# Performance work log

Measured on AMD Instinct MI355X. Metric: run time of the kernel, lower is better.

Reference implementation:

```python
import math
import jax
import jax.numpy as jnp
from jax import lax

D_MODEL = 1024
BATCH = 16
SEQ = 2048
DEPTH = 2

CTX_LEN = 256
EPS = 1e-6

HY_WIDTH = 256
HY_SHORT = 3
HY_EMB = 33
HY_BANDS = (HY_EMB - 1) // 2
HY_HIDDEN = 64
HY_DECAY_TARGET = 1e-2
HY_SHORT_DECAY_PCT = 0.3
HY_LONG_DECAY_PCT = 1.5

SSD_HEADS = 8
SSD_HEAD_DIM = 64
SSD_INNER = SSD_HEADS * SSD_HEAD_DIM
SSD_GROUPS = 2
SSD_STATE = 128
SSD_CONV = 3
SSD_CHUNK = 128
SSD_XBC = SSD_INNER + 2 * SSD_GROUPS * SSD_STATE

FN_WIDTH = 256
FN_GROUPS = 4
FN_GROUP_DIM = FN_WIDTH // FN_GROUPS

D_MIX = HY_WIDTH + SSD_INNER + FN_WIDTH

OFF_HY = 0
OFF_Z = OFF_HY + 3 * HY_WIDTH
OFF_XBC = OFF_Z + SSD_INNER
OFF_DT = OFF_XBC + SSD_XBC
OFF_FN = OFF_DT + 2 * SSD_HEADS
D_IN_PROJ = OFF_FN + FN_WIDTH

PEER_HEADS = 8
PEER_TOPK = 16
N_KEYS = 128
N_EXPERTS = N_KEYS * N_KEYS
PEER_QDIM = 256
PEER_HALF = PEER_QDIM // 2
PEER_BLOCK = 128


def rmsnorm(x, g):
    xf = x.astype(jnp.float32)
    y = xf * lax.rsqrt(jnp.mean(xf * xf, axis=-1, keepdims=True) + EPS)
    return y.astype(x.dtype) * g


def modulate(h, shift, scale):
    return h * (1 + scale) + shift


def dwconv(u, w, b):
    k_w, ch = w.shape
    y = lax.conv_general_dilated(u, w.astype(u.dtype)[:, None, :], window_strides=(1,),
                                 padding=[(k_w // 2, k_w // 2)],
                                 dimension_numbers=('NWC', 'WIO', 'NWC'), feature_group_count=ch)
    return y + b


def hyena_filter(seq_len, w1, b1, w2, b2, w3, freq):
    f32 = jnp.float32
    t = jnp.linspace(0.0, 1.0, seq_len, dtype=f32)[:, None]
    w = 2.0 * math.pi * jnp.arange(seq_len, dtype=f32)[:, None] / seq_len
    f = jnp.linspace(1e-4, HY_BANDS - 1, HY_BANDS, dtype=f32)[None, :]
    z = jnp.concatenate([t, jnp.cos(f * w), -jnp.sin(f * w)], axis=-1)
    fr = freq.astype(f32)
    h = jnp.sin(fr * (z @ w1.astype(f32) + b1.astype(f32)))
    h = jnp.sin(fr * (h @ w2.astype(f32) + b2.astype(f32)))
    h = h @ w3.astype(f32)
    max_decay = math.log(HY_DECAY_TARGET) / HY_SHORT_DECAY_PCT
    min_decay = math.log(HY_DECAY_TARGET) / HY_LONG_DECAY_PCT
    deltas = jnp.abs(jnp.linspace(min_decay, max_decay, HY_WIDTH, dtype=f32))
    window = jnp.exp(-t * deltas)
    h_fwd = h[:, :HY_WIDTH] * window
    h_bwd = h[:, HY_WIDTH:] * window
    k = jnp.concatenate([h_fwd, jnp.zeros((1, HY_WIDTH), f32), jnp.flip(h_bwd[1:], axis=0)], axis=0)
    return k * lax.rsqrt(jnp.sum(k * k, axis=0, keepdims=True) + EPS)


def long_conv(u, k, bias):
    seq_len = u.shape[1]
    uf = u.astype(jnp.float32)
    u_hat = jnp.fft.rfft(uf, n=2 * seq_len, axis=1)
    k_hat = jnp.fft.rfft(k, n=2 * seq_len, axis=0)
    y = jnp.fft.irfft(u_hat * k_hat[None], n=2 * seq_len, axis=1)[:, :seq_len]
    return (y + uf * bias.astype(jnp.float32)).astype(u.dtype)


def hyena_mixer(u, conv_w, conv_b, w1, b1, w2, b2, w3, freq, bias):
    u = dwconv(u, conv_w, conv_b)
    v, x1, x2 = jnp.split(u, 3, axis=-1)
    k = hyena_filter(u.shape[1], w1, b1, w2, b2, w3, freq)
    return x1 * long_conv(x2 * v, k, bias)


def fourier_mixer(u):
    b, seq_len, _ = u.shape
    uf = u.astype(jnp.float32).reshape(b, seq_len, FN_GROUPS, FN_GROUP_DIM)
    y = jnp.fft.fft2(uf, axes=(1, 3), norm='ortho').real
    return y.reshape(b, seq_len, FN_WIDTH).astype(u.dtype)


def ssd_scan(x, dt, a, bm, cm, h0, with_output):
    f32 = jnp.float32
    b, seq_len, n_heads, hd = x.shape
    n_groups, n_state = bm.shape[2], bm.shape[3]
    hg = n_heads // n_groups
    q = SSD_CHUNK
    nc = seq_len // q
    xdt = (x.astype(f32) * dt[..., None]).reshape(b, nc, q, n_groups, hg, hd)
    a_cum = jnp.cumsum((dt * a).reshape(b, nc, q, n_groups, hg), axis=2)
    bc = bm.astype(f32).reshape(b, nc, q, n_groups, n_state)
    decay_end = jnp.exp(a_cum[:, :, -1:] - a_cum)
    states = jnp.einsum('bcjgn,bcjgkp->bcgkpn', bc, decay_end[..., None] * xdt)
    chunk_decay = jnp.exp(a_cum[:, :, -1])

    def step(h, inp):
        s, d = inp
        return h * d[..., None, None] + s, h

    h_last, h_in = lax.scan(step, h0, (jnp.moveaxis(states, 1, 0), jnp.moveaxis(chunk_decay, 1, 0)))
    if not with_output:
        return h_last
    h_in = jnp.moveaxis(h_in, 0, 1)
    cc = cm.astype(f32).reshape(b, nc, q, n_groups, n_state)
    lower = jnp.tril(jnp.ones((q, q), dtype=bool))[:, :, None, None]
    seg = a_cum[:, :, :, None] - a_cum[:, :, None, :]
    lmat = jnp.where(lower, jnp.exp(jnp.where(lower, seg, 0.0)), 0.0)
    cb = jnp.einsum('bcign,bcjgn->bcijg', cc, bc)
    y_diag = jnp.einsum('bcijgk,bcjgkp->bcigkp', cb[..., None] * lmat, xdt)
    y_off = jnp.einsum('bcign,bcgkpn->bcigkp', cc, h_in) * jnp.exp(a_cum)[..., None]
    return (y_diag + y_off).reshape(b, seq_len, n_heads, hd), h_last


def gated_group_rmsnorm(y, z, g):
    b, seq_len, _ = y.shape
    yf = (y * jax.nn.silu(z.astype(jnp.float32))).reshape(b, seq_len, SSD_GROUPS, SSD_INNER // SSD_GROUPS)
    yf = yf * lax.rsqrt(jnp.mean(yf * yf, axis=-1, keepdims=True) + EPS)
    return yf.reshape(b, seq_len, SSD_INNER).astype(z.dtype) * g


def ssd_mixer(z, xbc, dt_raw, conv_w, conv_b, dt_bias, a_log, d_skip, norm_g, h0_fwd, h0_bwd, with_output):
    f32 = jnp.float32
    b, seq_len, _ = xbc.shape
    gn = SSD_GROUPS * SSD_STATE
    xbc = jax.nn.silu(dwconv(xbc, conv_w, conv_b))
    x = xbc[..., :SSD_INNER].reshape(b, seq_len, SSD_HEADS, SSD_HEAD_DIM)
    bm = xbc[..., SSD_INNER:SSD_INNER + gn].reshape(b, seq_len, SSD_GROUPS, SSD_STATE)
    cm = xbc[..., SSD_INNER + gn:].reshape(b, seq_len, SSD_GROUPS, SSD_STATE)
    dt = jax.nn.softplus(dt_raw.astype(f32).reshape(b, seq_len, 2, SSD_HEADS) + dt_bias.astype(f32))
    a = -jnp.exp(a_log.astype(f32))
    flip = lambda arr: jnp.flip(arr, axis=1)
    out_f = ssd_scan(x, dt[:, :, 0], a[0], bm, cm, h0_fwd, with_output)
    out_b = ssd_scan(flip(x), flip(dt[:, :, 1]), a[1], flip(bm), flip(cm), h0_bwd, with_output)
    if not with_output:
        return None, out_f, out_b
    y_f, h_f = out_f
    y_b, h_b = out_b
    y = y_f + flip(y_b) + d_skip.astype(f32)[:, None] * x.astype(f32)
    y = gated_group_rmsnorm(y.reshape(b, seq_len, SSD_INNER), z, norm_g)
    return y, h_f, h_b


def peer_ffn(h, wq, k1, k2, u_tab, v_tab):
    f32 = jnp.float32
    b, seq_len, d = h.shape
    n_tok = b * seq_len
    hf = h.reshape(n_tok, d)
    q = (hf @ wq).reshape(n_tok, PEER_HEADS, 2, PEER_HALF).astype(f32)
    s1 = jnp.einsum('thd,nd->thn', q[:, :, 0], k1.astype(f32))
    s2 = jnp.einsum('thd,nd->thn', q[:, :, 1], k2.astype(f32))
    v1, i1 = lax.top_k(s1, PEER_TOPK)
    v2, i2 = lax.top_k(s2, PEER_TOPK)
    cand = (v1[..., :, None] + v2[..., None, :]).reshape(n_tok, PEER_HEADS, PEER_TOPK * PEER_TOPK)
    sc, ci = lax.top_k(cand, PEER_TOPK)
    e1 = jnp.take_along_axis(i1, ci // PEER_TOPK, axis=-1)
    e2 = jnp.take_along_axis(i2, ci % PEER_TOPK, axis=-1)
    idx = (e1 * N_KEYS + e2).reshape(n_tok, PEER_HEADS * PEER_TOPK)
    gates = jax.nn.softmax(sc, axis=-1).reshape(n_tok, PEER_HEADS * PEER_TOPK)
    nb = n_tok // PEER_BLOCK

    def block(args):
        hb, ib, gb = args
        us = jnp.take(u_tab, ib, axis=0)
        act = jax.nn.gelu(jnp.einsum('td,tkd->tk', hb, us).astype(f32)) * gb
        vs = jnp.take(v_tab, ib, axis=0)
        return jnp.einsum('tk,tkd->td', act.astype(hb.dtype), vs)

    out = lax.map(block, (hf.reshape(nb, PEER_BLOCK, d), idx.reshape(nb, PEER_BLOCK, -1),
                          gates.reshape(nb, PEER_BLOCK, -1)))
    return out.reshape(b, seq_len, d).astype(h.dtype)


def trunk_layer(xl, xc, c, c_ctx, p, ctx_out):
    f32 = jnp.float32
    mod_l = (jax.nn.silu(c) @ p['w_ada'] + p['b_ada'])[:, None, :]
    mod_c = jax.nn.silu(c_ctx) @ p['w_ada'] + p['b_ada']
    sh1, sc1, ga1, sh2, sc2, ga2 = jnp.split(mod_l, 6, axis=-1)
    csh1, csc1, cga1, csh2, csc2, cga2 = jnp.split(mod_c, 6, axis=-1)
    pl = modulate(rmsnorm(xl, p['g_norm1']), sh1, sc1) @ p['w_in']
    pc = modulate(rmsnorm(xc, p['g_norm1']), csh1, csc1) @ p['w_in']
    ssd_w = (p['ssd_conv_w'], p['ssd_conv_b'], p['ssd_dt_bias'], p['ssd_a_log'], p['ssd_d'], p['ssd_norm_g'])

    def ssd_cols(proj):
        return proj[..., OFF_Z:OFF_XBC], proj[..., OFF_XBC:OFF_DT], proj[..., OFF_DT:OFF_FN]

    h0 = jnp.zeros((xl.shape[0], SSD_GROUPS, SSD_HEADS // SSD_GROUPS, SSD_HEAD_DIM, SSD_STATE), f32)
    yc_ssd, hc_fwd, hc_bwd = ssd_mixer(*ssd_cols(pc), *ssd_w, h0, h0, ctx_out)
    yl_ssd, _, _ = ssd_mixer(*ssd_cols(pl), *ssd_w, hc_fwd, hc_bwd, True)

    def token_mix(proj, y_ssd):
        y_hy = hyena_mixer(proj[..., OFF_HY:OFF_Z], p['hy_conv_w'], p['hy_conv_b'], p['hf_w1'], p['hf_b1'],
                           p['hf_w2'], p['hf_b2'], p['hf_w3'], p['hf_freq'], p['hy_bias'])
        y_fn = fourier_mixer(proj[..., OFF_FN:D_IN_PROJ])
        return jnp.concatenate([y_hy, y_ssd.astype(y_hy.dtype), y_fn], axis=-1) @ p['w_out']

    def channel_mix(h_in, shift, scale):
        return peer_ffn(modulate(rmsnorm(h_in, p['g_norm2']), shift, scale),
                        p['peer_wq'], p['peer_k1'], p['peer_k2'], p['peer_u'], p['peer_v'])

    xl = xl + ga1 * token_mix(pl, yl_ssd)
    xl = xl + ga2 * channel_mix(xl, sh2, sc2)
    if ctx_out:
        xc = xc + cga1 * token_mix(pc, yc_ssd)
# ... rest of the reference not shown
```

## Files before the change

### kernel.hip

```cpp
#include <hip/hip_runtime.h>
#include <hip/hip_cooperative_groups.h>
#include <cstdio>
namespace cg = cooperative_groups;

#ifndef PH_MASK
#define PH_MASK 0xFFFF
#endif
#ifndef PEER_REPS
#define PEER_REPS 1
#endif
#ifndef EXTRA_SYNCS
#define EXTRA_SYNCS 0
#endif
#ifndef REP_MASK
#define REP_MASK 0
#endif
#ifndef ONE_LAUNCH
#define ONE_LAUNCH 1
#endif

typedef unsigned short u16;
typedef unsigned int u32;
typedef __attribute__((ext_vector_type(8))) short bf16x8;
typedef __attribute__((ext_vector_type(16))) float f32x16;
// ... 73 lines not shown
DI unsigned xb_add(unsigned* p, unsigned v) { return __hip_atomic_fetch_add(p, v, __ATOMIC_RELAXED, __HIP_MEMORY_SCOPE_AGENT); }
DI unsigned xb_xcc_id() { return (unsigned)__builtin_amdgcn_s_getreg((3 << 11) | 20) & 0xFu; }
#define XB_SPIN(cond, bar) do { unsigned _sp = 0; while (cond) { __builtin_amdgcn_s_sleep(1); \
    if ((++_sp & 255u) == 0u) { if (xb_ld(&(bar)[XB_TMO])) break; if (_sp > XB_SPIN_CAP) { atomicAdd(&(bar)[XB_TMO], 1u); break; } } } } while (0)
struct XcdBarrier { unsigned* bar; unsigned x; volatile LAS unsigned* st; };
DI XcdBarrier xcd_barrier_post(unsigned* bar, volatile LAS unsigned* st) {
  XcdBarrier b; b.bar = bar; b.x = xb_xcc_id(); b.st = st;
  if (threadIdx.x == 0) (void)xb_add(&bar[XB_XCNT(b.x)], 1u);
  return b;
}
DI void xcd_barrier_complete(unsigned* bar, unsigned x, unsigned& nloc, unsigned& nx) {
  const unsigned G = gridDim.x * gridDim.y * gridDim.z;
  unsigned sum, cnt, mine, sp = 0u;
  for (;;) {
    sum = 0u; cnt = 0u; mine = 0u;
#pragma unroll
    for (unsigned j = 0; j < 16; ++j) { const unsigned c = xb_ld(&bar[XB_XCNT(j)]); sum += c; cnt += (c > 0u) ? 1u : 0u; mine = (j == x) ? c : mine; }
    if (sum == G) break;
    __builtin_amdgcn_s_sleep(1);
    if ((++sp & 255u) == 0u) { if (xb_ld(&bar[XB_TMO])) break; if (sp > XB_SPIN_CAP) { atomicAdd(&bar[XB_TMO], 1u); break; } }
  }
  nloc = mine > 0u ? mine : 1u; nx = cnt > 0u ? cnt : 1u;
}
DI void xcd_barrier(const XcdBarrier& b) {
  asm volatile("s_waitcnt vmcnt(0)" ::: "memory");
  __syncthreads();
  if (threadIdx.x == 0) {
    unsigned* bar = b.bar;
    __builtin_amdgcn_s_waitcnt(0);
    unsigned nloc = b.st[0], nx = b.st[1];
    if (nloc == 0u) { xcd_barrier_complete(bar, b.x, nloc, nx); b.st[0] = nloc; b.st[1] = nx; }
    const unsigned old = xb_add(&bar[XB_XSUB(b.x)], 1u);
    const unsigned gen = old / nloc;
    if (old + 1u == (gen + 1u) * nloc) {
      __builtin_amdgcn_fence(__ATOMIC_RELEASE, "agent");
      asm volatile("s_waitcnt vmcnt(0)" ::: "memory");
      const unsigned og = xb_add(&bar[XB_TOP], 1u);
      const unsigned tg = og / nx;
      if (og + 1u == (tg + 1u) * nx) xb_add(&bar[XB_TOPGEN], 1u);
      else XB_SPIN(xb_ld(&bar[XB_TOPGEN]) == tg, bar);
      __builtin_amdgcn_fence(__ATOMIC_ACQUIRE, "agent");
      xb_add(&bar[XB_XGEN(b.x)], 1u);
      asm volatile("s_waitcnt vmcnt(0)" ::: "memory");
    } else {
      XB_SPIN(xb_ld(&bar[XB_XGEN(b.x)]) == gen, bar);
      __builtin_amdgcn_fence(__ATOMIC_ACQUIRE, "agent");
      asm volatile("s_waitcnt vmcnt(0)" ::: "memory");
    }
  }
  __syncthreads();
}


template <bool SWAP, class AF, class BF, class EF>
DI void gemm_tile(const AF& af, const BF& bfn, const EF& ef, int m0, int n0, int K, char* smem) {
  u16* As = (u16*)smem;
  u16* Bs = As + 2 * 128 * 40;
  const int tid = TID(), lane = tid & 63, w = tid >> 6;
  const int wm = w >> 1, wn = w & 1, l32 = lane & 31, h = lane >> 5;
  const int lrow = (tid >> 6) * 16 + ((tid >> 5) & 1) * 8 + ((tid >> 2) & 1) * 4 + ((tid >> 3) & 3), lk = (tid & 3) * 8;
  f32x16 acc[2][2];
#pragma unroll
  for (int i = 0; i < 2; ++i)
#pragma unroll
    for (int j = 0; j < 2; ++j)
#pragma unroll
      for (int r = 0; r < 16; ++r) acc[i][j][r] = 0.f;
  u32x4 ra0, ra1, rb0, rb1;
  const int nk = K >> 5;
  ra0 = *(const u32x4*)af(m0 + lrow, lk);
  ra1 = *(const u32x4*)af(m0 + lrow + 64, lk);
  rb0 = *(const u32x4*)bfn(n0 + lrow, lk);
  rb1 = *(const u32x4*)bfn(n0 + lrow + 64, lk);
  *(u32x4*)&As[(lrow) * 40 + lk] = ra0;
  *(u32x4*)&As[(lrow + 64) * 40 + lk] = ra1;
  *(u32x4*)&Bs[(lrow) * 40 + lk] = rb0;
  *(u32x4*)&Bs[(lrow + 64) * 40 + lk] = rb1;
  {
    const int k1 = (nk > 1) ? 32 + lk : lk;
    ra0 = *(const u32x4*)af(m0 + lrow, k1);
    ra1 = *(const u32x4*)af(m0 + lrow + 64, k1);
    rb0 = *(const u32x4*)bfn(n0 + lrow, k1);
    rb1 = *(const u32x4*)bfn(n0 + lrow + 64, k1);
  }
  __syncthreads();
  for (int kt = 0; kt < nk; ++kt) {
    const int cur = kt & 1;
    const u16* Ab = As + cur * 128 * 40;
    const u16* Bb = Bs + cur * 128 * 40;
#pragma unroll
    for (int ks = 0; ks < 2; ++ks) {
      bf16x8 a[2], b[2];
#pragma unroll
      for (int i = 0; i < 2; ++i) {
        a[i] = *(const bf16x8*)&Ab[(wm * 64 + i * 32 + l32) * 40 + ks * 16 + h * 8];
        b[i] = *(const bf16x8*)&Bb[(wn * 64 + i * 32 + l32) * 40 + ks * 16 + h * 8];
      }
#pragma unroll
      for (int i = 0; i < 2; ++i)
#pragma unroll
        for (int j = 0; j < 2; ++j)
          acc[i][j] = SWAP ? __builtin_amdgcn_mfma_f32_32x32x16_bf16(b[j], a[i], acc[i][j], 0, 0, 0)
                           : __builtin_amdgcn_mfma_f32_32x32x16_bf16(a[i], b[j], acc[i][j], 0, 0, 0);
    }
    {
      u16* An = As + (cur ^ 1) * 128 * 40;
      u16* Bn = Bs + (cur ^ 1) * 128 * 40;
      *(u32x4*)&An[(lrow) * 40 + lk] = ra0;
      *(u32x4*)&An[(lrow + 64) * 40 + lk] = ra1;
      *(u32x4*)&Bn[(lrow) * 40 + lk] = rb0;
      *(u32x4*)&Bn[(lrow + 64) * 40 + lk] = rb1;
      const int kn = (kt + 2 < nk) ? kt + 2 : nk - 1;
      const int k0 = kn * 32 + lk;
      ra0 = *(const u32x4*)af(m0 + lrow, k0);
      ra1 = *(const u32x4*)af(m0 + lrow + 64, k0);
      rb0 = *(const u32x4*)bfn(n0 + lrow, k0);
      rb1 = *(const u32x4*)bfn(n0 + lrow + 64, k0);
    }
    __syncthreads();
  }
#pragma unroll
  for (int i = 0; i < 2; ++i)
#pragma unroll
    for (int j = 0; j < 2; ++j)
#pragma unroll
      for (int rg = 0; rg < 4; ++rg) {
        const int m = SWAP ? (m0 + wm * 64 + i * 32 + l32) : (m0 + wm * 64 + i * 32 + rg * 8 + h * 4);
        const int n = SWAP ? (n0 + wn * 64 + j * 32 + rg * 8 + h * 4) : (n0 + wn * 64 + j * 32 + l32);
        ef(m, n, acc[i][j][rg * 4 + 0], acc[i][j][rg * 4 + 1], acc[i][j][rg * 4 + 2], acc[i][j][rg * 4 + 3]);
      }
}

DI float wave_sum(float v) {
#pragma unroll
  for (int o = 32; o >= 1; o >>= 1) v += __shfl_xor(v, o);
  return v;
}
DI float silu_f(float x) { return x / (1.f + __expf(-x)); }
DI float gelu_tanh(float x) {
  const float u = 0.7978845608028654f * (x + 0.044715f * x * x * x);
  return 0.5f * x * (1.f + tanhf(u));
}

DI const float* xrow_ptr(const Params& p, bool from_input, int b, int pos) {
  if (pos < CTXL) return (from_input ? p.in[I_CTX] : WSP(const float, OFF_XC)) + ((size_t)b * CTXL + pos) * D;
  return (from_input ? p.in[I_X] : (const float*)p.out) + ((size_t)b * SEQ + (pos - CTXL)) * D;
}
DI float* xrow_wptr(const Params& p, int b, int pos) {
  if (pos < CTXL) return WSP(float, OFF_XC) + ((size_t)b * CTXL + pos) * D;
  return p.out + ((size_t)b * SEQ + (pos - CTXL)) * D;
}

DI void phase_prologue(const Params& p, int bid, int nblk, char* smem) {
  const int tid = TID();
  const int gtid = bid * NTHR + tid, gn = nblk * NTHR;
  {
    float* scs = (float*)smem;
    for (int it = bid; it < 192; it += nblk) {
      const int l = it / 96, col0 = (it % 96) * 64;
      for (int e = tid; e < 17 * 1024; e += NTHR) {
        const int j = e >> 10, k = e & 1023;
        const float v = (j < 16) ? p.in[I_C][j * 1024 + k] : p.in[I_CCTX][k];
        scs[e] = v / (1.f + expf(-v));
      }
      __syncthreads();
      const int col = tid & 63, kq = tid >> 6;
      float acc[17];
#pragma unroll
      for (int j = 0; j < 17; ++j) acc[j] = 0.f;
      const float* wa = p.in[I_WADA] + (size_t)l * 1024 * 6144 + col0 + col;
      for (int k0 = kq * 256; k0 < kq * 256 + 256; k0 += 8) {
        float wv[8];
#pragma unroll
        for (int kk = 0; kk < 8; ++kk) wv[kk] = wa[(size_t)(k0 + kk) * 6144];
#pragma unroll
        for (int kk = 0; kk < 8; ++kk)
#pragma unroll
          for (int j = 0; j < 17; ++j) acc[j] += scs[j * 1024 + k0 + kk] * wv[kk];
      }
      __syncthreads();
// ... 205 lines not shown
      for (int i = 0; i < 8; ++i) {
        const float yn = x[hh * 8 + i] * rs * g[c0 + i];
        y[i] = yn * (1.f + mod[1024 + c0 + i]) + mod[c0 + i];
      }
      uint4 o = {pack2(y[0], y[1]), pack2(y[2], y[3]), pack2(y[4], y[5]), pack2(y[6], y[7])};
      *(uint4*)&WSP(u16, OFF_ACT)[(size_t)row * 1024 + c0] = o;
    }
  }
}

constexpr float U_SCALE = 64.f, V_SCALE = 4.f;
DI void phase_tables(const Params& p, int l, int bid, int nblk) {
  const int gtid = bid * NTHR + TID(), gn = nblk * NTHR;
  unsigned char* dst = WSP(unsigned char, OFF_XBCA);
  for (int e = gtid; e < 2 * 16384 * 64; e += gn) {
    const int which = e / (16384 * 64), r = e % (16384 * 64);
    const float sc = which ? V_SCALE : U_SCALE;
    const float* src = (which ? p.in[I_PV] : p.in[I_PU]) + (size_t)l * 16384 * 1024 + (size_t)r * 16;
    u32 o[4];
#pragma unroll
    for (int q = 0; q < 4; ++q) {
      const float4 a = *(const float4*)(src + q * 4);
      int v = __builtin_amdgcn_cvt_pk_fp8_f32(a.x * sc, a.y * sc, 0, false);
      v = __builtin_amdgcn_cvt_pk_fp8_f32(a.z * sc, a.w * sc, v, true);
      o[q] = (u32)v;
    }
    uint4 ov = {o[0], o[1], o[2], o[3]};
    *(uint4*)&dst[(size_t)e * 16] = ov;
  }
}

DI void phase_inproj(const Params& p, int l, int bid, int nblk, char* smem) {
  const u16* A = WSP(const u16, OFF_ACT);
  const u16* B = WSP(const u16, OFF_WIN) + (size_t)l * NIN * 1024;
  u16* PHY = WSP(u16, OFF_PHY);
  u16* PZ = WSP(u16, OFF_PZ);
  u16* PXBC = WSP(u16, OFF_PXBC);
  u16* PQT = WSP(u16, OFF_PQT);
  float* DT = WSP(float, OFF_DT);
  auto af = [=](int m, int k) { return A + (size_t)m * 1024 + k; };
  auto bfn = [=](int n, int k) { return B + (size_t)n * 1024 + k; };
  auto efT = [=](int m, int n, float v0, float v1, float v2, float v3) {
    const uint2 o = {pack2(v0, v1), pack2(v2, v3)};
    if (n < 768) *(uint2*)&PHY[(size_t)m * 768 + n] = o;
    else if (n < 1280) *(uint2*)&PZ[(size_t)m * 512 + (n - 768)] = o;
    else if (n < 2304) *(uint2*)&PXBC[(size_t)m * 1024 + (n - 1280)] = o;
    else if (n >= 2816 && n < 2832) { float4 f = {v0, v1, v2, v3}; *(float4*)&DT[(size_t)m * 16 + (n - 2816)] = f; }
  };
  auto efN = [=](int m, int n, float v0, float v1, float v2, float v3) {
    const int b = m / TPB, pos = m % TPB, np = n - 2304;
    uint2 o = {pack2(v0, v1), pack2(v2, v3)};
    *(uint2*)&PQT[((size_t)(b * 512 + np)) * TPB + pos] = o;
  };
  const int ntile = (ROWS / 128) * (NIN / 128);
  const int vb = (nblk % 8 == 0) ? (bid & 7) * (nblk >> 3) + (bid >> 3) : bid;
  for (int t = vb; t < ntile; t += nblk) {
    const int mt = t / (NIN / 128), nt = t % (NIN / 128);
    if (nt >= 18 && nt < 22) gemm_tile<false>(af, bfn, efN, mt * 128, nt * 128, 1024, smem);
    else gemm_tile<true>(af, bfn, efT, mt * 128, nt * 128, 1024, smem);
  }
}

DI void unpack8(const uint4& v, float* f) {
  f[0] = bflo(v.x); f[1] = bfhi(v.x); f[2] = bflo(v.y); f[3] = bfhi(v.y);
  f[4] = bflo(v.z); f[5] = bfhi(v.z); f[6] = bflo(v.w); f[7] = bfhi(v.w);
}
DI void phase_prep(const Params& p, int l, int bid, int nblk, char* smem) {
  const int tid = TID();
  u16* tile = (u16*)smem;
  const u16* PHY = WSP(const u16, OFF_PHY);
  const u16* PXBC = WSP(const u16, OFF_PXBC);
  u16* UT = WSP(u16, OFF_UT);
  u16* X1C = WSP(u16, OFF_X1C);
  u16* XBCA = WSP(u16, OFF_XBCA);
  u16* TX = WSP(u16, OFF_TX);
  const float* hw = p.in[I_HYCW] + l * 3 * 768;
  const float* hb = p.in[I_HYCB] + l * 768;
  const float* sw = p.in[I_SCW] + l * 3 * 1024;
  const float* sb = p.in[I_SCB] + l * 1024;
  const int cg8 = (tid & 31) * 8, pg = tid >> 5;
  for (int it = bid; it < NB * 36 * 6; it += nblk) {
    const int pass = it % 6, bt = it / 6;
    const int b = bt / 36, pt = bt % 36, pos0 = pt * 64;
    const int seg_lo = (pos0 < CTXL) ? 0 : CTXL, seg_hi = (pos0 < CTXL) ? CTXL : TPB;
    const size_t rbase = (size_t)b * TPB;
    const int pfirst = pos0 + pg * 8;
    bool transposed = false;
    if (pass <= 1) {
      if (l == 1 && pos0 < CTXL) continue;
      float cv0[8][8];
#pragma unroll
      for (int sg = 0; sg < 2; ++sg) {
        if (pass == 0 && sg == 1) break;
        const int sgrp = (pass == 0) ? 1 : (sg == 0 ? 0 : 2);
        const int col = sgrp * 256 + cg8;
        float w0[8], w1[8], w2[8], bb[8];
#pragma unroll
        for (int e = 0; e < 8; ++e) { w0[e] = hw[col + e]; w1[e] = hw[768 + col + e]; w2[e] = hw[1536 + col + e]; bb[e] = hb[col + e]; }
        uint4 raw[10];
#pragma unroll
        for (int k = 0; k < 10; ++k) {
          const int pn = pfirst + k - 1;
          raw[k] = (pn >= seg_lo && pn < seg_hi) ? *(const uint4*)&PHY[(rbase + pn) * 768 + col] : make_uint4(0u, 0u, 0u, 0u);
        }
        float xm[8], x0[8], xp[8];
        unpack8(raw[0], xm);
        unpack8(raw[1], x0);
#pragma unroll
        for (int k = 0; k < 8; ++k) {
          unpack8(raw[k + 2], xp);
          float o[8];
#pragma unroll
// ... 222 lines not shown

DI void hyena_item(const Params& p, int l, int it) {
  const int lane = TID() & 63, w = TID() >> 6;
  int c, f, L, posoff, tt0, ntile;
  if (it < 2048) { c = it >> 3; f = l; L = 2048; posoff = CTXL; tt0 = (it & 7) * 256 + w * 64; ntile = 32; }
  else { c = it - 2048; f = 2; L = 256; posoff = 0; tt0 = w * 64; ntile = 4; }
  const u16* R0 = WSP(const u16, OFF_RF) + ((size_t)(f * 256 + c) * 2) * RSTR;
  const u16* R1 = R0 + RSTR;
  const u16* UT = WSP(const u16, OFF_UT);
  const int l16 = lane & 15, kg = lane >> 4;
  f32x4 acc[4];
#pragma unroll
  for (int i = 0; i < 4; ++i) acc[i] = (f32x4){0.f, 0.f, 0.f, 0.f};
  const u16* ub = UT + ((size_t)(c * 16 + l16)) * TPB + posoff + kg * 8;
  const u16* rsel = (l16 & 1) ? (R1 - 1) : R0;
  const int nb = L - (tt0 + l16) + kg * 8;
  for (int s0 = 0; s0 < L; s0 += 32) {
    const bf16x8 bfrag = *(const bf16x8*)(ub + s0);
#pragma unroll
    for (int i = 0; i < 4; ++i) {
      const u32* ap = (const u32*)(rsel + (nb - 16 * i + s0));
      union { u32 u[4]; bf16x8 v; } au;
      au.u[0] = ap[0]; au.u[1] = ap[1]; au.u[2] = ap[2]; au.u[3] = ap[3];
      acc[i] = __builtin_amdgcn_mfma_f32_16x16x32_bf16(au.v, bfrag, acc[i], 0, 0, 0);
    }
  }
  float ssq = 0.f;
  for (int t = 0; t < ntile; ++t) ssq += WSP(const float, OFF_PART)[(size_t)(f * 32 + t) * 256 + c];
  const float scale = rsqrtf(ssq + EPSF);
  const float bias = p.in[I_HYBIAS][l * 256 + c];
  const u16* X1C = WSP(const u16, OFF_X1C);
  u16* YM = WSP(u16, OFF_ACT);
  const int b = l16;
#pragma unroll
  for (int i = 0; i < 4; ++i)
#pragma unroll
    for (int r = 0; r < 4; ++r) {
      const int t = tt0 + 16 * i + kg * 4 + r;
      const size_t row = (size_t)b * TPB + posoff + t;
      const float u = bf2f(UT[((size_t)(c * 16 + b)) * TPB + posoff + t]);
      const float x1 = bf2f(X1C[row * 256 + c]);
      YM[row * 1024 + c] = f2bf(x1 * (scale * acc[i][r] + bias * u));
    }
}

DI void hyena_item_lat(const Params& p, int l, int it) {
  const int lane = TID() & 63, w = TID() >> 6;
  const int c = it >> 2, f = l, L = 2048, posoff = CTXL;
  const int tt0 = (it & 3) * 512 + w * 128;
  const u16* R0 = WSP(const u16, OFF_RF) + ((size_t)(f * 256 + c) * 2) * RSTR;
  const u16* R1 = R0 + RSTR;
  const u16* UT = WSP(const u16, OFF_UT);
  const int l16 = lane & 15, kg = lane >> 4;
  asm volatile("s_waitcnt vmcnt(0)" ::: "memory");
  f32x4 acc[8];
#pragma unroll
  for (int i = 0; i < 8; ++i) acc[i] = (f32x4){0.f, 0.f, 0.f, 0.f};
  const u16* ub = UT + ((size_t)(c * 16 + l16)) * TPB + posoff + kg * 8;
  const u16* rsel = (l16 & 1) ? (R1 - 1) : R0;
  const int nb = L - (tt0 + l16) + kg * 8;
  union AF { u32 u[4]; bf16x8 v; };
  AF a[16];
  bf16x8 bq[8];
#define HY_LOADA(dst, off) { const u32* ap_ = (const u32*)(rsel + (off)); dst.u[0] = ap_[0]; dst.u[1] = ap_[1]; dst.u[2] = ap_[2]; dst.u[3] = ap_[3]; }
#pragma unroll
  for (int i = 0; i < 8; ++i) HY_LOADA(a[i], nb - 16 * i)
#pragma unroll
  for (int v = 1; v < 4; ++v) {
    HY_LOADA(a[(0 - 2 * v) & 15], nb + 32 * v)
    HY_LOADA(a[(1 - 2 * v) & 15], nb - 16 + 32 * v)
  }
#pragma unroll
  for (int v = 0; v < 4; ++v) bq[v] = *(const bf16x8*)(ub + 32 * v);
#pragma unroll 1
  for (int sb = 0; sb < L; sb += 256) {
#pragma unroll
    for (int u = 0; u < 8; ++u) {
      const int s0 = sb + 32 * u;
      const int spf = (s0 + 128 < L) ? s0 + 128 : L - 32;
      HY_LOADA(a[(8 - 2 * u) & 15], nb + spf)
      HY_LOADA(a[(9 - 2 * u) & 15], nb - 16 + spf)
      bq[(u + 4) & 7] = *(const bf16x8*)(ub + spf);
      __builtin_amdgcn_sched_barrier(0);
#pragma unroll
      for (int i = 0; i < 8; ++i) acc[i] = __builtin_amdgcn_mfma_f32_16x16x32_bf16(a[(i - 2 * u) & 15].v, bq[u & 7], acc[i], 0, 0, 0);
      __builtin_amdgcn_sched_barrier(0);
    }
  }
#undef HY_LOADA
  float ssq = 0.f;
  for (int t = 0; t < 32; ++t) ssq += WSP(const float, OFF_PART)[(size_t)(f * 32 + t) * 256 + c];
  const float scale = rsqrtf(ssq + EPSF);
  const float bias = p.in[I_HYBIAS][l * 256 + c];
  const u16* X1C = WSP(const u16, OFF_X1C);
  u16* YM = WSP(u16, OFF_ACT);
  const int b = l16;
#pragma unroll
  for (int i = 0; i < 8; ++i)
#pragma unroll
    for (int r = 0; r < 4; ++r) {
      const int t = tt0 + 16 * i + kg * 4 + r;
      const size_t row = (size_t)b * TPB + posoff + t;
      const float uu = bf2f(UT[((size_t)(c * 16 + b)) * TPB + posoff + t]);
      const float x1 = bf2f(X1C[row * 256 + c]);
      YM[row * 1024 + c] = f2bf(x1 * (scale * acc[i][r] + bias * uu));
    }
}

DI void fnet_item(const Params& p, int it, char* smem) {
  const u16* PQT = WSP(const u16, OFF_PQT);
  u16* YM = WSP(u16, OFF_ACT);
  if (it < 512) {
    const int mt = it >> 5, nt = it & 31;
    const u16* A = WSP(const u16, OFF_DFT);
    auto af = [=](int m, int k) { return A + (size_t)m * 4096 + k; };
    auto bfn = [=](int n, int k) {
      const int b = n >> 8, n2 = n & 255, g = n2 >> 6, kk = n2 & 63, pq = k >> 11, t = k & 2047;
      return PQT + ((size_t)(b * 512 + g * 128 + pq * 64 + kk)) * TPB + CTXL + t;
    };
    auto ef = [=](int m, int n, float v0, float v1, float v2, float v3) {
      const int b = n >> 8, n2 = n & 255;
      const uint2 o = {pack2(v0, v1), pack2(v2, v3)};
      *(uint2*)&YM[((size_t)b * TPB + CTXL + m) * 1024 + 768 + n2] = o;
    };
    gemm_tile<true>(af, bfn, ef, mt * 128, nt * 128, 4096, smem);
  } else {
    const int i2 = it - 512, mt = i2 >> 5, nt = i2 & 31;
    const u16* A = WSP(const u16, OFF_DFTC);
    auto af = [=](int m, int k) { return A + (size_t)m * 512 + k; };
    auto bfn = [=](int n, int k) {
      const int b = n >> 8, n2 = n & 255, g = n2 >> 6, kk = n2 & 63, pq = k >> 8, t = k & 255;
      return PQT + ((size_t)(b * 512 + g * 128 + pq * 64 + kk)) * TPB + t;
    };
    auto ef = [=](int m, int n, float v0, float v1, float v2, float v3) {
      const int b = n >> 8, n2 = n & 255;
      const uint2 o = {pack2(v0, v1), pack2(v2, v3)};
      *(uint2*)&YM[((size_t)b * TPB + m) * 1024 + 768 + n2] = o;
    };
    gemm_tile<true>(af, bfn, ef, mt * 128, nt * 128, 512, smem);
  }
}

DI void phase_mixers(const Params& p, int l, int bid, int nblk, char* smem, int rep = 0) {
  for (int it = bid; it < 256; it += nblk) ssd_item(p, l, it, smem);
  const int nf = (l == 0) ? 576 : 512;
  const int nh = (l == 0) ? 1280 : 1024;
  int* ctr = WSP(int, OFF_CTR) + l + 2 * rep;
  int* sitem = (int*)(smem + LDS_BYTES - 16);
  for (;;) {
    if (TID() == 0) *sitem = atomicAdd(ctr, 1);
    __syncthreads();
    const int it = *sitem;
    __syncthreads();
    if (it >= nf + nh) break;
    if (it < nf) fnet_item(p, it, smem);
    else if (it - nf < 1024) hyena_item_lat(p, l, it - nf);
    else hyena_item(p, l, it - nf + 1024);
  }
}

DI void phase_ssd_combine(const Params& p, int l, int bid, int nblk) {
  const int lane = TID() & 63, w = TID() >> 6;
  const u16* YF = WSP(const u16, OFF_PXBC);
  const u16* YB = YF + (size_t)ROWS * 512;
  const u16* XBCA = WSP(const u16, OFF_XBCA);
  const u16* PZ = WSP(const u16, OFF_PZ);
  u16* YM = WSP(u16, OFF_ACT);
  const float* ng = p.in[I_SNG] + l * 512;
  const int c0 = lane * 8;
  const float dsk = p.in[I_SD][l * 8 + (c0 >> 6)];
  for (int row = bid * 4 + w; row < ROWS; row += nblk * 4) {
    const int pos = row % TPB;
    if (l == 1 && pos < CTXL) continue;
    const uint4 vf = *(const uint4*)(YF + (size_t)row * 512 + c0);
    const uint4 vb = *(const uint4*)(YB + (size_t)row * 512 + c0);
    const uint4 vx = *(const uint4*)(XBCA + (size_t)row * 1024 + c0);
    const uint4 vz = *(const uint4*)(PZ + (size_t)row * 512 + c0);
    const u32 af_[4] = {vf.x, vf.y, vf.z, vf.w}, ab_[4] = {vb.x, vb.y, vb.z, vb.w};
    const u32 ax_[4] = {vx.x, vx.y, vx.z, vx.w}, az_[4] = {vz.x, vz.y, vz.z, vz.w};
    float y[8];
    float ss = 0.f;
#pragma unroll
    for (int i = 0; i < 4; ++i) {
      const float y0 = bflo(af_[i]) + bflo(ab_[i]) + dsk * bflo(ax_[i]);
      const float y1 = bfhi(af_[i]) + bfhi(ab_[i]) + dsk * bfhi(ax_[i]);
      y[2 * i] = y0 * silu_f(bflo(az_[i]));
      y[2 * i + 1] = y1 * silu_f(bfhi(az_[i]));
      ss += y[2 * i] * y[2 * i] + y[2 * i + 1] * y[2 * i + 1];
    }
#pragma unroll
    for (int o = 16; o >= 1; o >>= 1) ss += __shfl_xor(ss, o);
    const float rs = rsqrtf(ss * (1.f / 256.f) + EPSF);
    float o8[8];
#pragma unroll
    for (int i = 0; i < 8; ++i) o8[i] = y[i] * rs * ng[c0 + i];
    uint4 o = {pack2(o8[0], o8[1]), pack2(o8[2], o8[3]), pack2(o8[4], o8[5]), pack2(o8[6], o8[7])};
    *(uint4*)&YM[(size_t)row * 1024 + 256 + c0] = o;
  }
}

DI void phase_outproj(const Params& p, int l, int bid, int nblk, char* smem) {
  const u16* A = WSP(const u16, OFF_ACT);
  const u16* B = WSP(const u16, OFF_WOUT) + (size_t)l * 1024 * 1024;
  const float* MOD = WSP(const float, OFF_MOD);
  const Params pp = p;
  auto af = [=](int m, int k) { return A + (size_t)m * 1024 + k; };
  auto bfn = [=](int n, int k) { return B + (size_t)n * 1024 + k; };
  auto ef = [=](int m, int n, float v0, float v1, float v2, float v3) {
    const int b = m / TPB, pos = m % TPB;
    const float4 ga = *(const float4*)&MOD[(size_t)(l * 17 + (pos < CTXL ? 16 : b)) * 6144 + 2048 + n];
    const float4 xo = *(const float4*)(xrow_ptr(pp, l == 0, b, pos) + n);
    const float4 o = {xo.x + ga.x * v0, xo.y + ga.y * v1, xo.z + ga.z * v2, xo.w + ga.w * v3};
    *(float4*)(xrow_wptr(pp, b, pos) + n) = o;
  };
  const int ntile = (ROWS / 128) * 8;
  const int vb = (nblk % 8 == 0) ? (bid & 7) * (nblk >> 3) + (bid >> 3) : bid;
  for (int t = vb; t < ntile; t += nblk) {
    const int mt = t >> 3, nt = t & 7;
    if (l == 1 && (mt % 18) < 2) continue;
    gemm_tile<true>(af, bfn, ef, mt * 128, nt * 128, 1024, smem);
  }
}

DI void phase_q(const Params& p, int l, int bid, int nblk, char* smem) {
  const u16* A = WSP(const u16, OFF_ACT);
  const u16* B = WSP(const u16, OFF_WQ) + (size_t)l * 2048 * 1024;
  u16* Q = WSP(u16, OFF_Q);
  auto af = [=](int m, int k) { return A + (size_t)m * 1024 + k; };
  auto bfn = [=](int n, int k) { return B + (size_t)n * 1024 + k; };
  auto ef = [=](int m, int n, float v0, float v1, float v2, float v3) {
    const uint2 o = {pack2(v0, v1), pack2(v2, v3)};
    *(uint2*)&Q[(size_t)m * 2048 + n] = o;
  };
  const int ntile = (ROWS / 128) * 16;
  const int vb = (nblk % 8 == 0) ? (bid & 7) * (nblk >> 3) + (bid >> 3) : bid;
  for (int t = vb; t < ntile; t += nblk) {
    const int mt = t >> 4, nt = t & 15;
    if (l == 1 && (mt % 18) < 2) continue;
    gemm_tile<true>(af, bfn, ef, mt * 128, nt * 128, 1024, smem);
  }
}

DI void phase_topk(const Params& p, int l, int bid, int nblk, char* smem) {
  const int tid = TID(), lane = tid & 63, w = tid >> 6, l32 = lane & 31, h = lane >> 5;
  u16* qs = (u16*)smem;
  float* sc = (float*)(smem + 64 * 136 * 2);
  const u16* Q = WSP(const u16, OFF_Q);
  float* TV = WSP(float, OFF_TV);
  int* TI = WSP(int, OFF_TI);
  for (int it = bid; it < (ROWS / 64) * 16; it += nblk) {
    const int hh = it & 15, rt = it >> 4;
    if (l == 1 && (rt % 36) < 4) continue;
    const int row0 = rt * 64;
#pragma unroll
    for (int i = 0; i < 4; ++i) {
      const int q = tid + 256 * i, r = q >> 4, ch = q & 15;
      *(uint4*)&qs[r * 136 + ch * 8] = *(const uint4*)&Q[(size_t)(row0 + r) * 2048 + hh * 128 + ch * 8];
    }
    __syncthreads();
    const u16* kb = WSP(const u16, OFF_K12) + (size_t)(l * 2 + (hh & 1)) * 16384;
    f32x16 acc[2];
#pragma unroll
    for (int i = 0; i < 2; ++i)
#pragma unroll
      for (int r = 0; r < 16; ++r) acc[i][r] = 0.f;
#pragma unroll
    for (int ks = 0; ks < 8; ++ks) {
      const bf16x8 bq = *(const bf16x8*)&kb[(w * 32 + l32) * 128 + ks * 16 + h * 8];
      const bf16x8 a0 = *(const bf16x8*)&qs[(l32) * 136 + ks * 16 + h * 8];
      const bf16x8 a1 = *(const bf16x8*)&qs[(32 + l32) * 136 + ks * 16 + h * 8];
      acc[0] = __builtin_amdgcn_mfma_f32_32x32x16_bf16(a0, bq, acc[0], 0, 0, 0);
      acc[1] = __builtin_amdgcn_mfma_f32_32x32x16_bf16(a1, bq, acc[1], 0, 0, 0);
    }
#pragma unroll
    for (int mt = 0; mt < 2; ++mt)
#pragma unroll
      for (int i = 0; i < 16; ++i) {
        const int r = mt * 32 + (i & 3) + 8 * (i >> 2) + 4 * h;
        sc[r * 133 + w * 33 + l32] = acc[mt][i];
      }
    __syncthreads();
    {
      const int r = tid >> 2, part = tid & 3;
      u32 key[32];
#pragma unroll
      for (int j = 0; j < 32; ++j) {
        const u32 u = __float_as_uint(sc[r * 133 + part * 33 + j]);
        const u32 ord = (u & 0x80000000u) ? ~u : (u | 0x80000000u);
        key[j] = (ord & ~127u) | (u32)(127 - (part * 32 + j));
      }
      float* tv = TV + ((size_t)(row0 + r) * 16 + hh) * 16;
      int* ti = TI + ((size_t)(row0 + r) * 16 + hh) * 16;
// ... 308 lines not shown
```

Baseline: 5.744 ms.

## Use 256-row GEMM tiles for in-proj, FNet and PEER query; simplify Hyena MFMA pipeline

Templates the shared GEMM tile on the M-fragment count so the input projection, FNet DFT GEMMs and PEER query GEMM use 256x128 tiles instead of 128x128, halving tile counts and improving B-operand reuse per tile. Tile index math and the FNet item counts are adjusted to match. Separately, the Hyena Toeplitz MFMA loop drops its deeper register prefetch ring (16 A fragments, 8 B fragments, sched barriers) for a simpler 8-fragment loop with inline loads. Larger tiles raise register and LDS use and leave fewer tiles for load balancing, and the Hyena change may expose more load latency.

New measurement: 5.540 ms. -3.6%, faster.

```diff
diff --git a/kernel.hip b/kernel.hip
--- a/kernel.hip
+++ b/kernel.hip
@@ -149,80 +149,80 @@
 }
 
 
-template <bool SWAP, class AF, class BF, class EF>
+template <bool SWAP, int MI, class AF, class BF, class EF>
 DI void gemm_tile(const AF& af, const BF& bfn, const EF& ef, int m0, int n0, int K, char* smem) {
+  constexpr int AROWS = MI * 64;
   u16* As = (u16*)smem;
-  u16* Bs = As + 2 * 128 * 40;
+  u16* Bs = As + 2 * AROWS * 40;
   const int tid = TID(), lane = tid & 63, w = tid >> 6;
   const int wm = w >> 1, wn = w & 1, l32 = lane & 31, h = lane >> 5;
   const int lrow = (tid >> 6) * 16 + ((tid >> 5) & 1) * 8 + ((tid >> 2) & 1) * 4 + ((tid >> 3) & 3), lk = (tid & 3) * 8;
-  f32x16 acc[2][2];
-#pragma unroll
-  for (int i = 0; i < 2; ++i)
+  f32x16 acc[MI][2];
+#pragma unroll
+  for (int i = 0; i < MI; ++i)
 #pragma unroll
     for (int j = 0; j < 2; ++j)
 #pragma unroll
       for (int r = 0; r < 16; ++r) acc[i][j][r] = 0.f;
-  u32x4 ra0, ra1, rb0, rb1;
+  u32x4 ra[MI], rb[2];
   const int nk = K >> 5;
-  ra0 = *(const u32x4*)af(m0 + lrow, lk);
-  ra1 = *(const u32x4*)af(m0 + lrow + 64, lk);
-  rb0 = *(const u32x4*)bfn(n0 + lrow, lk);
-  rb1 = *(const u32x4*)bfn(n0 + lrow + 64, lk);
-  *(u32x4*)&As[(lrow) * 40 + lk] = ra0;
-  *(u32x4*)&As[(lrow + 64) * 40 + lk] = ra1;
-  *(u32x4*)&Bs[(lrow) * 40 + lk] = rb0;
-  *(u32x4*)&Bs[(lrow + 64) * 40 + lk] = rb1;
+#pragma unroll
+  for (int i = 0; i < MI; ++i) ra[i] = *(const u32x4*)af(m0 + lrow + 64 * i, lk);
+#pragma unroll
+  for (int i = 0; i < 2; ++i) rb[i] = *(const u32x4*)bfn(n0 + lrow + 64 * i, lk);
+#pragma unroll
+  for (int i = 0; i < MI; ++i) *(u32x4*)&As[(lrow + 64 * i) * 40 + lk] = ra[i];
+#pragma unroll
+  for (int i = 0; i < 2; ++i) *(u32x4*)&Bs[(lrow + 64 * i) * 40 + lk] = rb[i];
   {
     const int k1 = (nk > 1) ? 32 + lk : lk;
-    ra0 = *(const u32x4*)af(m0 + lrow, k1);
-    ra1 = *(const u32x4*)af(m0 + lrow + 64, k1);
-    rb0 = *(const u32x4*)bfn(n0 + lrow, k1);
-    rb1 = *(const u32x4*)bfn(n0 + lrow + 64, k1);
+#pragma unroll
+    for (int i = 0; i < MI; ++i) ra[i] = *(const u32x4*)af(m0 + lrow + 64 * i, k1);
+#pragma unroll
+    for (int i = 0; i < 2; ++i) rb[i] = *(const u32x4*)bfn(n0 + lrow + 64 * i, k1);
   }
   __syncthreads();
   for (int kt = 0; kt < nk; ++kt) {
     const int cur = kt & 1;
-    const u16* Ab = As + cur * 128 * 40;
+    const u16* Ab = As + cur * AROWS * 40;
     const u16* Bb = Bs + cur * 128 * 40;
 #pragma unroll
     for (int ks = 0; ks < 2; ++ks) {
-      bf16x8 a[2], b[2];
-#pragma unroll
-      for (int i = 0; i < 2; ++i) {
-        a[i] = *(const bf16x8*)&Ab[(wm * 64 + i * 32 + l32) * 40 + ks * 16 + h * 8];
-        b[i] = *(const bf16x8*)&Bb[(wn * 64 + i * 32 + l32) * 40 + ks * 16 + h * 8];
-      }
-#pragma unroll
-      for (int i = 0; i < 2; ++i)
+      bf16x8 a[MI], b[2];
+#pragma unroll
+      for (int i = 0; i < MI; ++i) a[i] = *(const bf16x8*)&Ab[(wm * (MI * 32) + i * 32 + l32) * 40 + ks * 16 + h * 8];
+#pragma unroll
+      for (int i = 0; i < 2; ++i) b[i] = *(const bf16x8*)&Bb[(wn * 64 + i * 32 + l32) * 40 + ks * 16 + h * 8];
+#pragma unroll
+      for (int i = 0; i < MI; ++i)
 #pragma unroll
         for (int j = 0; j < 2; ++j)
           acc[i][j] = SWAP ? __builtin_amdgcn_mfma_f32_32x32x16_bf16(b[j], a[i], acc[i][j], 0, 0, 0)
                            : __builtin_amdgcn_mfma_f32_32x32x16_bf16(a[i], b[j], acc[i][j], 0, 0, 0);
     }
     {
-      u16* An = As + (cur ^ 1) * 128 * 40;
+      u16* An = As + (cur ^ 1) * AROWS * 40;
       u16* Bn = Bs + (cur ^ 1) * 128 * 40;
-      *(u32x4*)&An[(lrow) * 40 + lk] = ra0;
-      *(u32x4*)&An[(lrow + 64) * 40 + lk] = ra1;
-      *(u32x4*)&Bn[(lrow) * 40 + lk] = rb0;
-      *(u32x4*)&Bn[(lrow + 64) * 40 + lk] = rb1;
+#pragma unroll
+      for (int i = 0; i < MI; ++i) *(u32x4*)&An[(lrow + 64 * i) * 40 + lk] = ra[i];
+#pragma unroll
+      for (int i = 0; i < 2; ++i) *(u32x4*)&Bn[(lrow + 64 * i) * 40 + lk] = rb[i];
       const int kn = (kt + 2 < nk) ? kt + 2 : nk - 1;
       const int k0 = kn * 32 + lk;
-      ra0 = *(const u32x4*)af(m0 + lrow, k0);
-      ra1 = *(const u32x4*)af(m0 + lrow + 64, k0);
-      rb0 = *(const u32x4*)bfn(n0 + lrow, k0);
-      rb1 = *(const u32x4*)bfn(n0 + lrow + 64, k0);
+#pragma unroll
+      for (int i = 0; i < MI; ++i) ra[i] = *(const u32x4*)af(m0 + lrow + 64 * i, k0);
+#pragma unroll
+      for (int i = 0; i < 2; ++i) rb[i] = *(const u32x4*)bfn(n0 + lrow + 64 * i, k0);
     }
     __syncthreads();
   }
 #pragma unroll
-  for (int i = 0; i < 2; ++i)
+  for (int i = 0; i < MI; ++i)
 #pragma unroll
     for (int j = 0; j < 2; ++j)
 #pragma unroll
       for (int rg = 0; rg < 4; ++rg) {
-        const int m = SWAP ? (m0 + wm * 64 + i * 32 + l32) : (m0 + wm * 64 + i * 32 + rg * 8 + h * 4);
+        const int m = SWAP ? (m0 + wm * (MI * 32) + i * 32 + l32) : (m0 + wm * (MI * 32) + i * 32 + rg * 8 + h * 4);
         const int n = SWAP ? (n0 + wn * 64 + j * 32 + rg * 8 + h * 4) : (n0 + wn * 64 + j * 32 + l32);
         ef(m, n, acc[i][j][rg * 4 + 0], acc[i][j][rg * 4 + 1], acc[i][j][rg * 4 + 2], acc[i][j][rg * 4 + 3]);
       }
@@ -534,12 +534,12 @@
     uint2 o = {pack2(v0, v1), pack2(v2, v3)};
     *(uint2*)&PQT[((size_t)(b * 512 + np)) * TPB + pos] = o;
   };
-  const int ntile = (ROWS / 128) * (NIN / 128);
+  const int ntile = (ROWS / 256) * (NIN / 128);
   const int vb = (nblk % 8 == 0) ? (bid & 7) * (nblk >> 3) + (bid >> 3) : bid;
   for (int t = vb; t < ntile; t += nblk) {
     const int mt = t / (NIN / 128), nt = t % (NIN / 128);
-    if (nt >= 18 && nt < 22) gemm_tile<false>(af, bfn, efN, mt * 128, nt * 128, 1024, smem);
-    else gemm_tile<true>(af, bfn, efT, mt * 128, nt * 128, 1024, smem);
+    if (nt >= 18 && nt < 22) gemm_tile<false, 4>(af, bfn, efN, mt * 256, nt * 128, 1024, smem);
+    else gemm_tile<true, 4>(af, bfn, efT, mt * 256, nt * 128, 1024, smem);
   }
 }
 
@@ -868,7 +868,6 @@
   const u16* R1 = R0 + RSTR;
   const u16* UT = WSP(const u16, OFF_UT);
   const int l16 = lane & 15, kg = lane >> 4;
-  asm volatile("s_waitcnt vmcnt(0)" ::: "memory");
   f32x4 acc[8];
 #pragma unroll
   for (int i = 0; i < 8; ++i) acc[i] = (f32x4){0.f, 0.f, 0.f, 0.f};
@@ -876,31 +875,20 @@
   const u16* rsel = (l16 & 1) ? (R1 - 1) : R0;
   const int nb = L - (tt0 + l16) + kg * 8;
   union AF { u32 u[4]; bf16x8 v; };
-  AF a[16];
-  bf16x8 bq[8];
+  AF a[8];
 #define HY_LOADA(dst, off) { const u32* ap_ = (const u32*)(rsel + (off)); dst.u[0] = ap_[0]; dst.u[1] = ap_[1]; dst.u[2] = ap_[2]; dst.u[3] = ap_[3]; }
 #pragma unroll
-  for (int i = 0; i < 8; ++i) HY_LOADA(a[i], nb - 16 * i)
-#pragma unroll
-  for (int v = 1; v < 4; ++v) {
-    HY_LOADA(a[(0 - 2 * v) & 15], nb + 32 * v)
-    HY_LOADA(a[(1 - 2 * v) & 15], nb - 16 + 32 * v)
-  }
-#pragma unroll
-  for (int v = 0; v < 4; ++v) bq[v] = *(const bf16x8*)(ub + 32 * v);
+  for (int i = 2; i < 8; ++i) HY_LOADA(a[i], nb - 16 * i)
 #pragma unroll 1
-  for (int sb = 0; sb < L; sb += 256) {
-#pragma unroll
-    for (int u = 0; u < 8; ++u) {
+  for (int sb = 0; sb < L; sb += 128) {
+#pragma unroll
+    for (int u = 0; u < 4; ++u) {
       const int s0 = sb + 32 * u;
-      const int spf = (s0 + 128 < L) ? s0 + 128 : L - 32;
-      HY_LOADA(a[(8 - 2 * u) & 15], nb + spf)
-      HY_LOADA(a[(9 - 2 * u) & 15], nb - 16 + spf)
-      bq[(u + 4) & 7] = *(const bf16x8*)(ub + spf);
-      __builtin_amdgcn_sched_barrier(0);
-#pragma unroll
-      for (int i = 0; i < 8; ++i) acc[i] = __builtin_amdgcn_mfma_f32_16x16x32_bf16(a[(i - 2 * u) & 15].v, bq[u & 7], acc[i], 0, 0, 0);
-      __builtin_amdgcn_sched_barrier(0);
+      HY_LOADA(a[(0 - 2 * u) & 7], nb + s0)
+      HY_LOADA(a[(1 - 2 * u) & 7], nb - 16 + s0)
+      const bf16x8 bfrag = *(const bf16x8*)(ub + s0);
+#pragma unroll
+      for (int i = 0; i < 8; ++i) acc[i] = __builtin_amdgcn_mfma_f32_16x16x32_bf16(a[(i - 2 * u) & 7].v, bfrag, acc[i], 0, 0, 0);
     }
   }
 #undef HY_LOADA
@@ -926,7 +914,7 @@
 DI void fnet_item(const Params& p, int it, char* smem) {
   const u16* PQT = WSP(const u16, OFF_PQT);
   u16* YM = WSP(u16, OFF_ACT);
-  if (it < 512) {
+  if (it < 256) {
     const int mt = it >> 5, nt = it & 31;
     const u16* A = WSP(const u16, OFF_DFT);
     auto af = [=](int m, int k) { return A + (size_t)m * 4096 + k; };
@@ -939,9 +927,9 @@
       const uint2 o = {pack2(v0, v1), pack2(v2, v3)};
       *(uint2*)&YM[((size_t)b * TPB + CTXL + m) * 1024 + 768 + n2] = o;
     };
-    gemm_tile<true>(af, bfn, ef, mt * 128, nt * 128, 4096, smem);
+    gemm_tile<true, 4>(af, bfn, ef, mt * 256, nt * 128, 4096, smem);
   } else {
-    const int i2 = it - 512, mt = i2 >> 5, nt = i2 & 31;
+    const int i2 = it - 256, mt = i2 >> 5, nt = i2 & 31;
     const u16* A = WSP(const u16, OFF_DFTC);
     auto af = [=](int m, int k) { return A + (size_t)m * 512 + k; };
     auto bfn = [=](int n, int k) {
@@ -953,13 +941,13 @@
       const uint2 o = {pack2(v0, v1), pack2(v2, v3)};
       *(uint2*)&YM[((size_t)b * TPB + m) * 1024 + 768 + n2] = o;
     };
-    gemm_tile<true>(af, bfn, ef, mt * 128, nt * 128, 512, smem);
+    gemm_tile<true, 4>(af, bfn, ef, mt * 256, nt * 128, 512, smem);
   }
 }
 
 DI void phase_mixers(const Params& p, int l, int bid, int nblk, char* smem, int rep = 0) {
   for (int it = bid; it < 256; it += nblk) ssd_item(p, l, it, smem);
-  const int nf = (l == 0) ? 576 : 512;
+  const int nf = (l == 0) ? 288 : 256;
   const int nh = (l == 0) ? 1280 : 1024;
   int* ctr = WSP(int, OFF_CTR) + l + 2 * rep;
   int* sitem = (int*)(smem + LDS_BYTES - 16);
@@ -1034,7 +1022,7 @@
   for (int t = vb; t < ntile; t += nblk) {
     const int mt = t >> 3, nt = t & 7;
     if (l == 1 && (mt % 18) < 2) continue;
-    gemm_tile<true>(af, bfn, ef, mt * 128, nt * 128, 1024, smem);
+    gemm_tile<true, 2>(af, bfn, ef, mt * 128, nt * 128, 1024, smem);
   }
 }
 
@@ -1048,12 +1036,12 @@
     const uint2 o = {pack2(v0, v1), pack2(v2, v3)};
     *(uint2*)&Q[(size_t)m * 2048 + n] = o;
   };
-  const int ntile = (ROWS / 128) * 16;
+  const int ntile = (ROWS / 256) * 16;
   const int vb = (nblk % 8 == 0) ? (bid & 7) * (nblk >> 3) + (bid >> 3) : bid;
   for (int t = vb; t < ntile; t += nblk) {
     const int mt = t >> 4, nt = t & 15;
-    if (l == 1 && (mt % 18) < 2) continue;
-    gemm_tile<true>(af, bfn, ef, mt * 128, nt * 128, 1024, smem);
+    if (l == 1 && (mt % 9) < 1) continue;
+    gemm_tile<true, 4>(af, bfn, ef, mt * 256, nt * 128, 1024, smem);
   }
 }
 
```
